# Kernel tuning notes

Measured on AMD Instinct MI355X. Metric: run time of the kernel, lower is better.

Reference implementation:

```python
"""Hybrid bidirectional encoder layer: Hymba-style parallel head groups (short gated convolution + grouped-query attention with QK-norm and 2-D axial rotary) sharing one input and one output projection, followed by a PEER product-key expert-retrieval channel mixer. 16 learned meta tokens are prepended to every sequence and dropped from the output.

Inputs:  x_prompt (BATCH, SEQ, D_MODEL), x_sample (DEC_BATCH, DEC_SEQ, D_MODEL), weights (leading DEPTH axis).
Outputs: (y_prompt (BATCH, SEQ, D_MODEL), y_sample (DEC_BATCH, DEC_SEQ, D_MODEL)).
"""
import jax, jax.numpy as jnp
from jax import lax

D_MODEL = 1024
BATCH = 16
SEQ = 2048
DEPTH = 1
DEC_BATCH = 8
DEC_SEQ = 2048

N_META = 16
GRID_W = 64
CONV_WIDTH = 512
CONV_GROUPS = 8
CONV_KERNEL = 3
N_HEADS = 8
N_KV_HEADS = 2
Q_PER_KV = N_HEADS // N_KV_HEADS
HEAD_DIM = 64
AXIS_DIM = HEAD_DIM // 2
ROPE_THETA = 10000.0
Q_BLOCK = 128
ATTN_WIDTH = N_HEADS * HEAD_DIM
KV_WIDTH = N_KV_HEADS * HEAD_DIM
MIX_WIDTH = CONV_WIDTH + ATTN_WIDTH
IN_WIDTH = 3 * CONV_WIDTH + ATTN_WIDTH + 2 * KV_WIDTH
IN_SPLITS = [CONV_WIDTH, 2 * CONV_WIDTH, 3 * CONV_WIDTH,
             3 * CONV_WIDTH + ATTN_WIDTH, 3 * CONV_WIDTH + ATTN_WIDTH + KV_WIDTH]
PEER_HEADS = 8
PEER_NKEYS = 128
PEER_EXPERTS = PEER_NKEYS * PEER_NKEYS
PEER_QDIM = 256
PEER_HALF = PEER_QDIM // 2
PEER_TOPK = 16
PEER_CHUNK = 256
EPS = 1e-6


def rmsnorm(x, g):
    x32 = x.astype(jnp.float32)
    y = x32 * lax.rsqrt(jnp.mean(x32 * x32, axis=-1, keepdims=True) + EPS)
    return (y * g.astype(jnp.float32)).astype(x.dtype)


def group_rmsnorm(x, g, n_groups):
    shp = x.shape
    x32 = x.astype(jnp.float32).reshape(shp[:-1] + (n_groups, shp[-1] // n_groups))
    y = x32 * lax.rsqrt(jnp.mean(x32 * x32, axis=-1, keepdims=True) + EPS)
    return (y.reshape(shp) * g.astype(jnp.float32)).astype(x.dtype)


def axial_rope_tables(n_tokens):
    rows = n_tokens // GRID_W
    row_ids = jnp.repeat(jnp.arange(rows, dtype=jnp.int32), GRID_W)
    col_ids = jnp.tile(jnp.arange(GRID_W, dtype=jnp.int32), rows)
    meta = jnp.zeros((N_META,), jnp.int32)
    row = jnp.concatenate([meta, row_ids]).astype(jnp.float32)
    col = jnp.concatenate([meta, col_ids]).astype(jnp.float32)
    freqs = ROPE_THETA ** (-jnp.arange(0, AXIS_DIM, 2, dtype=jnp.float32) / AXIS_DIM)
    ang_r = row[:, None] * freqs[None, :]
    ang_c = col[:, None] * freqs[None, :]
    return (jnp.cos(ang_r), jnp.sin(ang_r), jnp.cos(ang_c), jnp.sin(ang_c))


def _rotate(x, cos, sin):
    half = x.shape[-1] // 2
    x1, x2 = x[..., :half], x[..., half:]
    cos = cos[None, :, None, :]
    sin = sin[None, :, None, :]
    return jnp.concatenate([x1 * cos - x2 * sin, x2 * cos + x1 * sin], axis=-1)


def apply_axial_rope(x, tables):
    cos_r, sin_r, cos_c, sin_c = tables
    x32 = x.astype(jnp.float32)
    out = jnp.concatenate([_rotate(x32[..., :AXIS_DIM], cos_r, sin_r),
                           _rotate(x32[..., AXIS_DIM:], cos_c, sin_c)], axis=-1)
    return out.astype(x.dtype)


def attend_block(qb, k, v):
    s = jnp.einsum('bqgrd,bkgd->bgrqk', qb, k, preferred_element_type=jnp.float32) * (HEAD_DIM ** -0.5)
    p = jax.nn.softmax(s, axis=-1).astype(v.dtype)
    return jnp.einsum('bgrqk,bkgd->bqgrd', p, v)


def gqa_attention(q, k, v):
    Bx, L = q.shape[0], q.shape[1]
    n = L - N_META
    out_meta = attend_block(q[:, :N_META], k, v)
    q_real = q[:, N_META:].reshape(Bx, n // Q_BLOCK, Q_BLOCK, N_KV_HEADS, Q_PER_KV, HEAD_DIM)
    q_real = jnp.moveaxis(q_real, 1, 0)
    out_real = lax.map(lambda qb: attend_block(qb, k, v), q_real)
    out_real = jnp.moveaxis(out_real, 0, 1).reshape(Bx, n, N_KV_HEADS, Q_PER_KV, HEAD_DIM)
    return jnp.concatenate([out_meta, out_real], axis=1)


def depthwise_conv3(u, w):
    up = jnp.pad(u, ((0, 0), (1, 1), (0, 0)))
    return up[:, :-2] * w[0] + up[:, 1:-1] * w[1] + up[:, 2:] * w[2]


def peer_ffn(x, wq, subkeys, u_tab, v_tab):
    Bx, L, D = x.shape
    T = Bx * L
    xf = x.reshape(T, D)
    q = (xf @ wq).reshape(T, PEER_HEADS, 2, PEER_HALF)
    s = jnp.einsum('thpc,hpnc->thpn', q, subkeys, preferred_element_type=jnp.float32)
    sv, si = lax.top_k(s, PEER_TOPK)
    cand = (sv[..., 0, :, None] + sv[..., 1, None, :]).reshape(T, PEER_HEADS, PEER_TOPK * PEER_TOPK)
    cand_idx = (si[..., 0, :, None] * PEER_NKEYS + si[..., 1, None, :]).reshape(T, PEER_HEADS, PEER_TOPK * PEER_TOPK)
    cv, cp = lax.top_k(cand, PEER_TOPK)
    eidx = jnp.take_along_axis(cand_idx, cp, axis=-1)
    gates = jax.nn.softmax(cv, axis=-1).astype(x.dtype)
    pad = (-T) % PEER_CHUNK
    nc = (T + pad) // PEER_CHUNK
    xp = jnp.pad(xf, ((0, pad), (0, 0))).reshape(nc, PEER_CHUNK, D)
    ip = jnp.pad(eidx, ((0, pad), (0, 0), (0, 0))).reshape(nc, PEER_CHUNK, PEER_HEADS, PEER_TOPK)
    gp = jnp.pad(gates, ((0, pad), (0, 0), (0, 0))).reshape(nc, PEER_CHUNK, PEER_HEADS, PEER_TOPK)

    def chunk(args):
        xc, ic, gc = args
        uc = jnp.take(u_tab, ic, axis=0)
        a = jax.nn.gelu(jnp.einsum('thkd,td->thk', uc, xc), approximate=False) * gc
        vc = jnp.take(v_tab, ic, axis=0)
        return jnp.einsum('thk,thkd->td', a, vc)

    out = lax.map(chunk, (xp, ip, gp))
    return out.reshape(nc * PEER_CHUNK, D)[:T].reshape(Bx, L, D)


def layer(h, tables, norm_mix_g, w_in, conv_w, q_norm_g, k_norm_g, conv_out_g, attn_out_g,
          w_out, norm_ffn_g, peer_wq, peer_subkeys, peer_u, peer_v):
    Bx, L, _ = h.shape
    xn = rmsnorm(h, norm_mix_g)
    z = xn @ w_in
    gate_b, gate_c, hc, q, k, v = jnp.split(z, IN_SPLITS, axis=-1)
    y_conv = gate_b * depthwise_conv3(gate_c * hc, conv_w)
    y_conv = group_rmsnorm(y_conv, conv_out_g, CONV_GROUPS)
    q = rmsnorm(q.reshape(Bx, L, N_HEADS, HEAD_DIM), q_norm_g)
    k = rmsnorm(k.reshape(Bx, L, N_KV_HEADS, HEAD_DIM), k_norm_g)
    q = apply_axial_rope(q, tables).reshape(Bx, L, N_KV_HEADS, Q_PER_KV, HEAD_DIM)
    k = apply_axial_rope(k, tables)
    v = v.reshape(Bx, L, N_KV_HEADS, HEAD_DIM)
    y_attn = gqa_attention(q, k, v).reshape(Bx, L, ATTN_WIDTH)
    y_attn = group_rmsnorm(y_attn, attn_out_g, N_HEADS)
    h = h + jnp.concatenate([y_conv, y_attn], axis=-1) @ w_out
    h = h + peer_ffn(rmsnorm(h, norm_ffn_g), peer_wq, peer_subkeys, peer_u, peer_v)
    return h


def encode(x, meta_tokens, norm_mix_g, w_in, conv_w, q_norm_g, k_norm_g, conv_out_g, attn_out_g,
           w_out, norm_ffn_g, peer_wq, peer_subkeys, peer_u, peer_v):
    Bx, n, _ = x.shape
    meta = jnp.broadcast_to(meta_tokens.astype(x.dtype)[None], (Bx, N_META, D_MODEL))
    h = jnp.concatenate([meta, x], axis=1)
    tables = axial_rope_tables(n)
    for l in range(DEPTH):
        h = layer(h, tables, norm_mix_g[l], w_in[l], conv_w[l], q_norm_g[l], k_norm_g[l],
                  conv_out_g[l], attn_out_g[l], w_out[l], norm_ffn_g[l], peer_wq[l],
                  peer_subkeys[l], peer_u[l], peer_v[l])
    return h[:, N_META:]


def setup_inputs(seed: int = 0) -> dict:
    key = jax.random.key(seed)
    ks = jax.random.split(key, 16)
    nrm = jax.random.normal
    f32 = jnp.float32
    return {
        'x_prompt': nrm(ks[0], (BATCH, SEQ, D_MODEL), f32),
        'x_sample': nrm(ks[1], (DEC_BATCH, DEC_SEQ, D_MODEL), f32),
        'meta_tokens': nrm(ks[2], (N_META, D_MODEL), f32),
        'norm_mix_g': 1.0 + 0.05 * nrm(ks[3], (DEPTH, D_MODEL), f32),
        'w_in': nrm(ks[4], (DEPTH, D_MODEL, IN_WIDTH), f32) * D_MODEL ** -0.5,
        'conv_w': nrm(ks[5], (DEPTH, CONV_KERNEL, CONV_WIDTH), f32) * CONV_KERNEL ** -0.5,
        'q_norm_g': 1.0 + 0.05 * nrm(ks[6], (DEPTH, HEAD_DIM), f32),
        'k_norm_g': 1.0 + 0.05 * nrm(ks[7], (DEPTH, HEAD_DIM), f32),
        'conv_out_g': 1.0 + 0.05 * nrm(ks[8], (DEPTH, CONV_WIDTH), f32),
        'attn_out_g': 1.0 + 0.05 * nrm(ks[9], (DEPTH, ATTN_WIDTH), f32),
        'w_out': nrm(ks[10], (DEPTH, MIX_WIDTH, D_MODEL), f32) * MIX_WIDTH ** -0.5,
        'norm_ffn_g': 1.0 + 0.05 * nrm(ks[11], (DEPTH, D_MODEL), f32),
        'peer_wq': nrm(ks[12], (DEPTH, D_MODEL, PEER_HEADS * PEER_QDIM), f32) * D_MODEL ** -0.5,
        'peer_subkeys': nrm(ks[13], (DEPTH, PEER_HEADS, 2, PEER_NKEYS, PEER_HALF), f32) * PEER_HALF ** -0.5,
        'peer_u': nrm(ks[14], (DEPTH, PEER_EXPERTS, D_MODEL), f32) * D_MODEL ** -0.5,
        'peer_v': nrm(ks[15], (DEPTH, PEER_EXPERTS, D_MODEL), f32) * 0.25,
    }


def reference(x_prompt, x_sample, meta_tokens, norm_mix_g, w_in, conv_w, q_norm_g, k_norm_g,
              conv_out_g, attn_out_g, w_out, norm_ffn_g, peer_wq, peer_subkeys, peer_u, peer_v):
    y_prompt = encode(x_prompt, meta_tokens, norm_mix_g, w_in, conv_w, q_norm_g, k_norm_g,
                      conv_out_g, attn_out_g, w_out, norm_ffn_g, peer_wq, peer_subkeys, peer_u, peer_v)
    y_sample = encode(x_sample, meta_tokens, norm_mix_g, w_in, conv_w, q_norm_g, k_norm_g,
                      conv_out_g, attn_out_g, w_out, norm_ffn_g, peer_wq, peer_subkeys, peer_u, peer_v)
    return (y_prompt, y_sample)
```

## Files before the change

### kernel.hip

```cpp
#include <hip/hip_runtime.h>
#include <hip/hip_cooperative_groups.h>
#include <cstdint>
#include <cstdio>
namespace cg = cooperative_groups;

#ifndef MK_N_LAUNCHES
#define MK_N_LAUNCHES 1
#endif

typedef unsigned short bf16_t;
typedef short bf16x8 __attribute__((ext_vector_type(8)));
typedef float f32x4 __attribute__((ext_vector_type(4)));
typedef unsigned u32x4 __attribute__((ext_vector_type(4)));
typedef unsigned u32x2 __attribute__((ext_vector_type(2)));
#define LAS __attribute__((address_space(3)))

constexpr int NB = 24, NBP = 16, SEQ = 2048, DM = 1024, NTOK = NB * SEQ;
constexpr int NMETA = 16, INW = 2304, KROWS = 2112;
constexpr int NKEYS = SEQ + NMETA;
constexpr int PQ = 2048;
constexpr float EPS = 1e-6f;
constexpr float C2 = 0.125f * 1.4426950408889634f;
constexpr int NWAVES = 8, NTHR = 512;
constexpr int LDS_BYTES = 163840;
// ... 4 lines not shown
constexpr size_t WS_WIN = 1 * MiB;
constexpr size_t WS_WOUT = 6 * MiB;
constexpr size_t WS_WQ = 8 * MiB;
constexpr size_t WS_SUBK = 12 * MiB;
constexpr size_t WS_ZMETA = 12 * MiB + 512 * 1024;
constexpr size_t WS_ROPE = WS_ZMETA + 256 * 1024;
constexpr size_t WS_UT = 13 * MiB;
constexpr size_t WS_USC = 29 * MiB, WS_VSC = WS_USC + 64 * 1024;
constexpr size_t WS_SS = WS_USC + 256 * 1024;
constexpr size_t SLICE4 = (size_t)16384 * 128;
constexpr size_t WS_XA = 32 * MiB;
constexpr size_t WS_EI = WS_XA, WS_GT = WS_XA + 12 * MiB;
constexpr size_t WS_Z = 128 * MiB;
constexpr size_t WS_HB = WS_Z;
constexpr size_t WS_QP = WS_Z + 96 * MiB;
constexpr size_t WS_PB = WS_QP;
constexpr size_t WS_AB = WS_PB + (size_t)4 * 49152 * 128 * 4;
constexpr size_t WS_Q = 416 * MiB;
constexpr size_t WS_X8 = WS_Q;
constexpr size_t WS_KB = 464 * MiB;
constexpr size_t WS_VB = 477 * MiB;
constexpr size_t WS_END = 490 * MiB;
constexpr float X8SCALE = 8.0f;
constexpr float A8SCALE = 256.0f;

struct Args {
    const float* xp; const float* xs; const float* meta; const float* g_mix; const float* w_in; const float* conv_w;
    const float* qg; const float* kg; const float* conv_g; const float* attn_g; const float* w_out; const float* g_ffn;
    const float* wq; const float* subk; const float* pu; const float* pv;
    float* out; unsigned char* ws; int ph_lo, ph_hi;
};

__device__ __forceinline__ unsigned f2bf(float f) { unsigned u = __builtin_bit_cast(unsigned, f); return (u + 0x7fffu + ((u >> 16) & 1u)) >> 16; }
typedef float f32x2_pk __attribute__((ext_vector_type(2))); typedef __bf16 bf16x2_pk __attribute__((ext_vector_type(2)));
__device__ __forceinline__ unsigned pk2(float lo, float hi) { const f32x2_pk v = {lo, hi}; const bf16x2_pk b = __builtin_convertvector(v, bf16x2_pk); return __builtin_bit_cast(unsigned, b); }
__device__ __forceinline__ float bflo(unsigned w) { return __builtin_bit_cast(float, w << 16); }
__device__ __forceinline__ float bfhi(unsigned w) { return __builtin_bit_cast(float, w & 0xffff0000u); }
__device__ __forceinline__ float bf2f(bf16_t h) { return __builtin_bit_cast(float, (unsigned)h << 16); }
__device__ __forceinline__ void unpack8(u32x4 w, float* f) {
    f[0] = bflo(w.x); f[1] = bfhi(w.x); f[2] = bflo(w.y); f[3] = bfhi(w.y); f[4] = bflo(w.z); f[5] = bfhi(w.z); f[6] = bflo(w.w); f[7] = bfhi(w.w);
}
__device__ __forceinline__ u32x4 pack8(const float* f) { u32x4 w; w.x = pk2(f[0], f[1]); w.y = pk2(f[2], f[3]); w.z = pk2(f[4], f[5]); w.w = pk2(f[6], f[7]); return w; }
__device__ __forceinline__ float wave_sum(float v) {
#pragma unroll
    for (int o = 1; o < 64; o <<= 1) v += __shfl_xor(v, o);
    return v;
}
__device__ __forceinline__ float wave_max(float v) {
#pragma unroll
    for (int o = 1; o < 64; o <<= 1) v = fmaxf(v, __shfl_xor(v, o));
    return v;
}
__device__ __forceinline__ const float* xrow_ptr(const Args& a, int r) { return r < NBP * SEQ ? a.xp + (size_t)r * DM : a.xs + (size_t)(r - NBP * SEQ) * DM; }

__device__ __forceinline__ int permin(int n  ) {
    if (n >= 512 && n < 1536) { const int hc = (n - 512) >> 9, c = (n - 512) & 511; return 512 + (c >> 7) * 256 + hc * 128 + (c & 127); }
    if (n >= 1536 && n < 2048) { const int c = n - 1536, hh = c >> 6, half = (c >> 5) & 1; return 1536 + 256 * (hh >> 2) + 128 * half + 32 * (hh & 3) + (c & 31); }
    if (n >= 2048) { const int c = n - 2048, s = c >> 6, half = (c >> 5) & 1; return 2048 + 128 * half + 32 * s + (c & 31); }
    return n; }
__device__ __forceinline__ void p0_transpose_item(const float* W, int K, int N, bf16_t* WT, float* scr, int item, int lane, const float* gk = nullptr  , bool dperm = false) {
    const int nblk = N / 32, kb = item / nblk, nb = item % nblk, k0 = 64 * kb, n0 = 32 * nb, nd0 = dperm ? permin(n0) : n0;
#pragma unroll 8
    for (int i = 0; i < 32; ++i) { const int kk = 2 * i + (lane >> 5); scr[kk * 33 + (lane & 31)] = W[(size_t)(k0 + kk) * N + n0 + (lane & 31)] * (gk ? gk[k0 + kk] : 1.0f); }
    asm volatile("s_waitcnt lgkmcnt(0)" ::: "memory");
    const int c = lane & 7;
#pragma unroll
    for (int j = 0; j < 4; ++j) { const int n = (lane >> 3) + 8 * j; const float* s = scr + (8 * c) * 33 + n;
        u32x4 o; o.x = pk2(s[0 * 33], s[1 * 33]); o.y = pk2(s[2 * 33], s[3 * 33]); o.z = pk2(s[4 * 33], s[5 * 33]); o.w = pk2(s[6 * 33], s[7 * 33]);
        *(u32x4*)(WT + (size_t)(nd0 + n) * K + k0 + 8 * c) = o; }
    asm volatile("s_waitcnt lgkmcnt(0)" ::: "memory");
}
__device__ __forceinline__ void cast_region(const float* src, bf16_t* dst, size_t n, size_t gtid, size_t nthreads) {
    for (size_t i = gtid * 8; i < n; i += nthreads * 8) {
        const f32x4 a = *(const f32x4*)(src + i), b = *(const f32x4*)(src + i + 4);
        u32x4 o; o.x = pk2(a.x, a.y); o.y = pk2(a.z, a.w); o.z = pk2(b.x, b.y); o.w = pk2(b.z, b.w);
        *(u32x4*)(dst + i) = o;
    }
}
template <bool PERM64> __device__ __forceinline__ void table_fp4(const float* src, unsigned char* dst, float* scale, const float* gcol  , int gw, int NGW, int lane) {
    f32x4 v[4], vn[4], g[4];
#pragma unroll
    for (int j = 0; j < 4; ++j) g[j] = gcol ? *(const f32x4*)(gcol + lane * 16 + 4 * j) : (f32x4){1.f, 1.f, 1.f, 1.f};
    if (gw < 16384) {
#pragma unroll
        for (int j = 0; j < 4; ++j) v[j] = __builtin_nontemporal_load((const f32x4*)(src + (size_t)gw * DM + lane * 16 + 4 * j)); }
    for (int row = gw; row < 16384; row += NGW) {
        { const int rn = row + NGW < 16384 ? row + NGW : row;
#pragma unroll
          for (int j = 0; j < 4; ++j) vn[j] = __builtin_nontemporal_load((const f32x4*)(src + (size_t)rn * DM + lane * 16 + 4 * j)); }
        float m = 0.f;
#pragma unroll
        for (int j = 0; j < 4; ++j) { v[j] = v[j] * g[j]; m = fmaxf(fmaxf(m, fmaxf(fabsf(v[j].x), fabsf(v[j].y))), fmaxf(fabsf(v[j].z), fabsf(v[j].w))); }
// ... 49 lines not shown
        for (int r = 0; r < 16; ++r) red[(wave * 16 + r) * 64 + lane] = acc[r];
        __syncthreads();
        float* zmeta = (float*)(a.ws + WS_ZMETA);
        for (int o = tid; o < 1024; o += NTHR) { const int r = o >> 6, c = o & 63; float s = 0.f;
#pragma unroll
            for (int w = 0; w < 8; ++w) s += red[(w * 16 + r) * 64 + c];
            zmeta[r * INW + n0 + c] = s; }
        __syncthreads();
    }
    if (blockIdx.x == INW / 64) {
        float* rope = (float*)(a.ws + WS_ROPE);
        for (int i = tid; i < 64 * 16; i += NTHR) { const int pos = i >> 4, f = i & 15;
            const float freq = exp2f(-(float)f * (13.287712379549449f / 16.0f)); const float rev = (float)pos * freq * 0.15915494309189535f; const float fr = rev - floorf(rev);
            rope[2 * i] = __builtin_amdgcn_cosf(fr); rope[2 * i + 1] = __builtin_amdgcn_sinf(fr); }
    }
    if ((int)blockIdx.x > INW / 64 || G <= INW / 64 + 1) {
        float* scr = ldsf + wave * (64 * 33);
        constexpr int I_IN = (DM / 64) * (INW / 32), I_OUT = (DM / 64) * (DM / 32), I_WQ = (DM / 64) * (PQ / 32);
        const int first = (G <= INW / 64 + 1) ? 0 : INW / 64 + 1, nw = (G - first) * NWAVES;
        for (int it = ((int)blockIdx.x - first) * NWAVES + wave; it < I_IN + I_OUT + I_WQ; it += nw) {
            int r = it;
            if (r < I_IN) { p0_transpose_item(a.w_in, DM, INW, (bf16_t*)(a.ws + WS_WIN), scr, r, lane, nullptr, true); continue; } r -= I_IN;
            if (r < I_OUT) { p0_transpose_item(a.w_out, DM, DM, (bf16_t*)(a.ws + WS_WOUT), scr, r, lane); continue; } r -= I_OUT;
            p0_transpose_item(a.wq, DM, PQ, (bf16_t*)(a.ws + WS_WQ), scr, r, lane, a.g_ffn);
        }
    }
    {
        const size_t gtid = (size_t)blockIdx.x * NTHR + tid, nth = (size_t)G * NTHR;
        cast_region(a.subk, (bf16_t*)(a.ws + WS_SUBK), (size_t)16 * 128 * 128, gtid, nth);
        for (size_t i = gtid; i < (size_t)NTOK; i += nth) ((float*)(a.ws + WS_SS))[i] = 0.f;
    }
    {
        bf16_t* XA = (bf16_t*)(a.ws + WS_XA);
        f32x4 g[4], v[4], vn[4];
#pragma unroll
        for (int j = 0; j < 4; ++j) g[j] = *(const f32x4*)(a.g_mix + (lane + 64 * j) * 4);
        if (gw < NTOK) { const float* xr = xrow_ptr(a, gw);
#pragma unroll
            for (int j = 0; j < 4; ++j) v[j] = __builtin_nontemporal_load((const f32x4*)(xr + (lane + 64 * j) * 4)); }
        for (int r = gw; r < NTOK; r += NGW) {
            { const float* xn = xrow_ptr(a, r + NGW < NTOK ? r + NGW : r);
#pragma unroll
              for (int j = 0; j < 4; ++j) vn[j] = __builtin_nontemporal_load((const f32x4*)(xn + (lane + 64 * j) * 4)); }
            float ss = 0.f;
#pragma unroll
            for (int j = 0; j < 4; ++j) ss += v[j].x * v[j].x + v[j].y * v[j].y + v[j].z * v[j].z + v[j].w * v[j].w;
            const float rstd = 1.0f / sqrtf(wave_sum(ss) * (1.0f / DM) + EPS);
// ... 359 lines not shown
    rows16_load(wA, Ts, loff, mA); REC_LOAD(rA, TCL(t_beg));
    pm_load(mA, EIDX, TCL(t_beg + 2 * NWQ), seg);
    for (int t = t_beg; t < t_end; t += 2 * NWQ) {
        SCHED_FENCE();
        rows16_load(wB, Ts, loff, mB); REC_LOAD(rB, TCL(t + NWQ)); pm_load(mB, EIDX, TCL(t + 3 * NWQ), seg);
        SCHED_FENCE();
        v_token(wA, rA, vl, oscale, lane, a.out + (size_t)t * DM + s4 * 256, do_store);
        SCHED_FENCE();
        rows16_load(wA, Ts, loff, mA); REC_LOAD(rA, TCL(t + 2 * NWQ)); pm_load(mA, EIDX, TCL(t + 4 * NWQ), seg);
        SCHED_FENCE();
        if (t + NWQ < t_end) v_token(wB, rB, vl, oscale, lane, a.out + (size_t)(t + NWQ) * DM + s4 * 256, do_store);
    }
#undef REC_LOAD
#undef TCL
#undef PEER_GEOM
}

namespace pg8 {
#define PG8_LAS __attribute__((address_space(3)))
typedef unsigned short bf16_t;
typedef short bf16x8 __attribute__((ext_vector_type(8)));
typedef float f32x4 __attribute__((ext_vector_type(4)));
typedef unsigned u32x4 __attribute__((ext_vector_type(4)));
constexpr int BM = 256, BK = 64, HALF = 128, HTB = HALF * BK * 2  , STAGE_BYTES = 8 * HTB, NXCD = 8, WGM = 8;

__host__ __device__ __forceinline__ int lds_byte(int r, int c) { const int st = (r >> 4) * 2 + (c >> 5), rr = r & 15, cc = c & 31, ob = rr * 64 + cc * 2; return st * 1024 + (ob ^ (((ob >> 9) & 1) << 5)); }
__host__ __device__ __forceinline__ void stage_rc(int b, int& R, int& C) { const int st = b / 1024, sb = b % 1024, swz = sb ^ (((sb >> 9) & 1) << 5); R = (st >> 1) * 16 + swz / 64; C = (st & 1) * 32 + (swz % 64) / 2; }
__host__ __device__ __forceinline__ int perm32(int rho) { const int n = rho >> 4, i = rho & 15; return 8 * (i >> 2) + 4 * n + (i & 3); }

struct Unit { int pm, pn; };
struct Gemm { const bf16_t* A; const bf16_t* Bt; int M, N, K; };

struct StaticOrder {
    int nM, nN, nwg, G, c;
    __host__ __device__ void init(int M, int N, int G_, int c_) { nM = M / BM; nN = N / BM; nwg = nM * nN; G = G_; c = c_; }
    __host__ __device__ bool next(int i, Unit& u) const {
        const long L = (long)i * G + c; if (L >= nwg) return false;
        int wgid = (int)L; { const int q = nwg / NXCD, r = nwg % NXCD, xcd = wgid % NXCD, off = wgid / NXCD; wgid = (xcd < r ? xcd * (q + 1) : r * (q + 1) + (xcd - r) * q) + off; }
        const int nig = WGM * nN, gid = wgid / nig, fm = gid * WGM, gsz = (nM - fm) < WGM ? (nM - fm) : WGM;
        u.pm = fm + ((wgid % nig) % gsz); u.pn = (wgid % nig) / gsz; return true;
    }
    __device__ __forceinline__ void a_ready(const Unit&) const {}
    __device__ __forceinline__ void done(const Unit&) const {}
};


// ... 49 lines not shown
            for (int e = 0; e < 8; ++e) { g0[e] = qg[8 * fq + e] * C2; g1[e] = qg[32 + 8 * fq + e] * C2; }
            const int hh = 4 * (pn - 6) + wc;
#pragma unroll
            for (int ai = 0; ai < 2; ++ai)
#pragma unroll
                for (int m = 0; m < 4; ++m) { const int r = row0 + ai * HALF + m * 16;
                    head_row<true>(acc[ai][0][m][0], acc[ai][0][m][1], acc[ai][1][m][0], acc[ai][1][m][1], g0, g1, r & 2047, fq, QB + (size_t)r * 512 + hh * 64 + 8 * fq); }
        } else {
            float g0[8], g1[8];
#pragma unroll
            for (int e = 0; e < 8; ++e) { g0[e] = kg[8 * fq + e]; g1[e] = kg[32 + 8 * fq + e]; }
            const int g = wc & 1;
#pragma unroll
            for (int ai = 0; ai < 2; ++ai)
#pragma unroll
                for (int m = 0; m < 4; ++m) { const int r = row0 + ai * HALF + m * 16, b = r >> 11, t = r & 2047; const size_t krow = ((size_t)(b * 2 + g) * KROWS + t) * 64 + 8 * fq;
                    if (wc < 2) head_row<true>(acc[ai][0][m][0], acc[ai][0][m][1], acc[ai][1][m][0], acc[ai][1][m][1], g0, g1, t, fq, KB + krow);
                    else head_row<false>(acc[ai][0][m][0], acc[ai][0][m][1], acc[ai][1][m][0], acc[ai][1][m][1], g0, g1, t, fq, VB + krow); }
        }
    }
};
struct EpiBf16 {
    static constexpr bool PERM = true, AFTER_DRAIN = false;
    bf16_t* O; int ldc;
    __device__ __forceinline__ void operator()(const f32x4 (&acc)[2][2][4][2], const Unit& u, int wr, int wc, int fr, int fq) const {
        const int row0 = u.pm * BM + wr * 64 + fr; const int col0 = u.pn * BM + wc * 32 + 8 * fq;
#pragma unroll
        for (int ai = 0; ai < 2; ++ai)
#pragma unroll
            for (int m = 0; m < 4; ++m) { bf16_t* rowp = O + (size_t)(row0 + ai * HALF + m * 16) * ldc + col0;
#pragma unroll
                for (int bj = 0; bj < 2; ++bj) { const f32x4 v0 = acc[ai][bj][m][0], v1 = acc[ai][bj][m][1];
                    u32x4 w; w.x = cvt_pk_bf16(v0[0], v0[1]); w.y = cvt_pk_bf16(v0[2], v0[3]); w.z = cvt_pk_bf16(v1[0], v1[1]); w.w = cvt_pk_bf16(v1[2], v1[3]);
                    *(u32x4*)(rowp + bj * HALF) = w; } }
    }
};
struct EpiResidNorm {
    static constexpr bool PERM = true, AFTER_DRAIN = false;
    const float* xp; const float* xs; float* out; int split_row; bf16_t* hb; unsigned char* h8; float* ss; float x8scale;
    __device__ __forceinline__ const float* xrow(int r, int col0) const { return (r < split_row ? xp + (size_t)r * 1024 : xs + (size_t)(r - split_row) * 1024) + col0; }
    __device__ __forceinline__ void operator()(const f32x4 (&acc)[2][2][4][2], const Unit& u, int wr, int wc, int fr, int fq) const {
        const int col0 = u.pn * BM + wc * 32 + 8 * fq, rbase = u.pm * BM + wr * 64 + fr;
        f32x4 xv[4][2][2];
#pragma unroll
        for (int m = 0; m < 4; ++m) { const float* xr = xrow(rbase + m * 16, col0);
#pragma unroll
            for (int bj = 0; bj < 2; ++bj) { xv[m][bj][0] = *(const f32x4*)(xr + bj * HALF); xv[m][bj][1] = *(const f32x4*)(xr + bj * HALF + 4); } }
#pragma unroll
        for (int ai = 0; ai < 2; ++ai)
#pragma unroll
            for (int m = 0; m < 4; ++m) { const int r = rbase + ai * HALF + m * 16;
                bf16_t* brow = hb + (size_t)r * 1024 + col0; unsigned char* qrow = h8 + (size_t)r * 1024 + col0; float s = 0.f;
                f32x4 h[2][2];
#pragma unroll
                for (int bj = 0; bj < 2; ++bj) { h[bj][0] = xv[m][bj][0] + acc[ai][bj][m][0]; h[bj][1] = xv[m][bj][1] + acc[ai][bj][m][1]; }
// ... 8 lines not shown
                    *(u32x2*)(qrow + bj * HALF) = (u32x2){w0, w1};
                    s += ((h0[0] * h0[0] + h0[1] * h0[1]) + (h0[2] * h0[2] + h0[3] * h0[3])) + ((h1[0] * h1[0] + h1[1] * h1[1]) + (h1[2] * h1[2] + h1[3] * h1[3])); }
                s += __shfl_xor(s, 16); s += __shfl_xor(s, 32);
                if (fq == 0) atomicAdd(ss + r, s); }
    }
};
struct EpiResid {
    static constexpr bool PERM = false, AFTER_DRAIN = false;
    const float* xp; const float* xs; float* out; int split_row;
    __device__ __forceinline__ void operator()(const f32x4 (&acc)[2][2][4][2], const Unit& u, int wr, int wc, int fr, int fq) const {
        const int col0 = u.pn * BM + wc * 32 + 4 * fq;
#pragma unroll
        for (int ai = 0; ai < 2; ++ai)
#pragma unroll
            for (int m = 0; m < 4; ++m) { const int r = u.pm * BM + ai * HALF + wr * 64 + m * 16 + fr;
                const float* xr = (r < split_row ? xp + (size_t)r * 1024 : xs + (size_t)(r - split_row) * 1024) + col0; float* orow = out + (size_t)r * 1024 + col0;
#pragma unroll
                for (int bj = 0; bj < 2; ++bj)
#pragma unroll
                    for (int n = 0; n < 2; ++n) { const f32x4 bs = *(const f32x4*)(xr + bj * HALF + n * 16); *(f32x4*)(orow + bj * HALF + n * 16) = bs + acc[ai][bj][m][n]; } }
    }
};

template <class Epi, class Sched, bool ALIGN_EPI = false, bool SP2 = false>
__device__ __forceinline__ void gemm_phase(PG8_LAS unsigned char* lds, const Gemm g, const Sched& S, const Epi& E) {
    const int tid = threadIdx.x, wid = __builtin_amdgcn_readfirstlane(tid >> 6), lane = tid & 63, wr = wid >> 2, wc = wid & 3, fr = lane & 15, fq = lane >> 4;
    const int K = g.K, nt = K / BK;
    unsigned voffA[2], voffB[2];
#pragma unroll
    for (int i = 0; i < 2; ++i) { int R, C; stage_rc(tid * 16 + i * 8192, R, C); const int Rb = Epi::PERM ? ((R & ~31) + perm32(R & 31)) : R;
        voffA[i] = (unsigned)(R * K + C) * 2u; voffB[i] = (unsigned)(Rb * K + C) * 2u; }
    const size_t kstep = (size_t)(BK * 2);
    const size_t hstep = (size_t)HALF * K * 2;
    const size_t tstep = 2 * hstep;
    const unsigned ldsw = (unsigned)wid * 1024u;
    const int aoff = lds_byte(wr * 64 + fr, fq * 8), boff = lds_byte(wc * 32 + fr, fq * 8);
#define PG8_SA(b, h) (((b) * 2 + (h)) * HTB)
#define PG8_SB(b, h) ((4 + (b) * 2 + (h)) * HTB)
#define PG8_STAGE(bufoff, gbase, voff) do { _Pragma("unroll") for (int _i = 0; _i < 2; ++_i) \
        __builtin_amdgcn_global_load_lds((const unsigned*)((const char*)(gbase) + (voff)[_i]), (PG8_LAS unsigned*)(lds + (bufoff) + ldsw + _i * 8192), 16, 0, 0); } while (0)
#define PG8_LDA(dst, b, h) do { _Pragma("unroll") for (int m = 0; m < 4; ++m) _Pragma("unroll") for (int k = 0; k < 2; ++k) dst[m][k] = *(const PG8_LAS bf16x8*)(lds + PG8_SA(b, h) + aoff + m * 2048 + k * 1024); } while (0)
#define PG8_LDB(dst, b, h) do { _Pragma("unroll") for (int n = 0; n < 2; ++n) _Pragma("unroll") for (int k = 0; k < 2; ++k) dst[n][k] = *(const PG8_LAS bf16x8*)(lds + PG8_SB(b, h) + boff + n * 2048 + k * 1024); } while (0)
#define PG8_MMA(ai, bj, At, Bt) do { __builtin_amdgcn_s_setprio(1); _Pragma("unroll") for (int m = 0; m < 4; ++m) _Pragma("unroll") for (int n = 0; n < 2; ++n) _Pragma("unroll") for (int k = 0; k < 2; ++k) \
        acc[ai][bj][m][n] = __builtin_amdgcn_mfma_f32_16x16x32_bf16(Bt[n][k], At[m][k], acc[ai][bj][m][n], 0, 0, 0); __builtin_amdgcn_s_setprio(0); } while (0)
#define PG8_WAIT_V(n) asm volatile("s_waitcnt vmcnt(" #n ")" ::: "memory")
#define PG8_WAIT_L(n) asm volatile("s_waitcnt lgkmcnt(" #n ")" ::: "memory")
#define PG8_BAR __builtin_amdgcn_s_barrier()
#define PG8_SCHED __builtin_amdgcn_sched_barrier(0)
    Unit cur, nxt; int ui = 0;
    if (!S.next(0, cur)) return;
    f32x4 acc[2][2][4][2];
#pragma unroll
    for (int a = 0; a < 2; ++a)
#pragma unroll
        for (int b = 0; b < 2; ++b)
#pragma unroll
            for (int m = 0; m < 4; ++m)
#pragma unroll
                for (int n = 0; n < 2; ++n) acc[a][b][m][n] = (f32x4){0.f, 0.f, 0.f, 0.f};
    bf16x8 At[4][2], B0[2][2], B1[2][2];
    const char* cA = (const char*)g.A + (size_t)cur.pm * tstep; const char* cB = (const char*)g.Bt + (size_t)cur.pn * tstep;
    S.a_ready(cur);
    if constexpr (SP2) {
        PG8_STAGE(PG8_SB(0, 0), cB, voffB); PG8_STAGE(PG8_SB(0, 1), cB + hstep, voffB); PG8_STAGE(PG8_SA(0, 0), cA, voffA); PG8_STAGE(PG8_SA(0, 1), cA + hstep, voffA);
        if (wr == 1) PG8_BAR;
        PG8_WAIT_V(2); PG8_BAR;
        PG8_STAGE(PG8_SB(1, 0), cB + kstep, voffB); PG8_STAGE(PG8_SA(1, 0), cA + kstep, voffA); PG8_STAGE(PG8_SB(1, 1), cB + hstep + kstep, voffB);
        PG8_WAIT_V(6); PG8_BAR;
    } else {
        PG8_STAGE(PG8_SB(0, 0), cB, voffB); PG8_STAGE(PG8_SA(0, 0), cA, voffA); PG8_STAGE(PG8_SB(0, 1), cB + hstep, voffB); PG8_STAGE(PG8_SA(0, 1), cA + hstep, voffA);
        if (wr == 1) PG8_BAR;
        PG8_WAIT_V(4); PG8_BAR;
        PG8_STAGE(PG8_SB(1, 0), cB + kstep, voffB); PG8_STAGE(PG8_SA(1, 0), cA + kstep, voffA); PG8_STAGE(PG8_SB(1, 1), cB + hstep + kstep, voffB);
        PG8_WAIT_V(6); PG8_BAR;
    }
    for (;;) {
        const bool has_next = S.next(ui + 1, nxt);
        const char* nA = has_next ? (const char*)g.A + (size_t)nxt.pm * tstep : cA; const char* nB = has_next ? (const char*)g.Bt + (size_t)nxt.pn * tstep : cB;
        for (int t = 0; t < nt; t += 2) {
            const bool last = (t == nt - 2);
            const char* a1 = cA + (size_t)(t + 1) * kstep;
            const char* a2 = last ? nA : cA + (size_t)(t + 2) * kstep; const char* b2 = last ? nB : cB + (size_t)(t + 2) * kstep;
            const char* a3 = a2 + kstep; const char* b3 = b2 + kstep;
            if (last && has_next) S.a_ready(nxt);
            if constexpr (SP2) {
            PG8_LDB(B0, 0, 0); PG8_LDB(B1, 0, 1); PG8_SCHED; PG8_LDA(At, 0, 0); PG8_STAGE(PG8_SA(1, 1), a1 + hstep, voffA);
            PG8_WAIT_V(8); PG8_WAIT_L(0); PG8_BAR; PG8_MMA(0, 0, At, B0); PG8_MMA(0, 1, At, B1); PG8_BAR; PG8_SCHED;
            PG8_LDA(At, 0, 1); PG8_STAGE(PG8_SB(0, 0), b2, voffB); PG8_STAGE(PG8_SB(0, 1), b2 + hstep, voffB); PG8_STAGE(PG8_SA(0, 0), a2, voffA);
            PG8_WAIT_V(8); PG8_WAIT_L(0); PG8_BAR; PG8_MMA(1, 0, At, B0); PG8_MMA(1, 1, At, B1); PG8_BAR; PG8_SCHED;
            PG8_LDB(B0, 1, 0); PG8_LDB(B1, 1, 1); PG8_SCHED; PG8_LDA(At, 1, 0); PG8_STAGE(PG8_SA(0, 1), a2 + hstep, voffA);
            PG8_WAIT_V(8); PG8_WAIT_L(0); PG8_BAR; PG8_MMA(0, 0, At, B0); PG8_MMA(0, 1, At, B1); PG8_BAR; PG8_SCHED;
            PG8_LDA(At, 1, 1); PG8_STAGE(PG8_SB(1, 0), b3, voffB); PG8_STAGE(PG8_SB(1, 1), b3 + hstep, voffB); PG8_STAGE(PG8_SA(1, 0), a3, voffA);
            PG8_WAIT_V(8); PG8_WAIT_L(0); PG8_BAR; PG8_MMA(1, 0, At, B0); PG8_MMA(1, 1, At, B1); PG8_BAR; PG8_SCHED;
            } else {
            PG8_LDB(B0, 0, 0); PG8_SCHED; PG8_LDA(At, 0, 0); PG8_STAGE(PG8_SA(1, 1), a1 + hstep, voffA);
            PG8_WAIT_L(8); PG8_BAR; PG8_WAIT_L(0); PG8_MMA(0, 0, At, B0); PG8_BAR; PG8_SCHED;
            PG8_LDB(B1, 0, 1); PG8_STAGE(PG8_SB(0, 0), b2, voffB);
            PG8_BAR; PG8_WAIT_L(0); PG8_MMA(0, 1, At, B1); PG8_BAR;
            PG8_LDA(At, 0, 1); PG8_STAGE(PG8_SA(0, 0), a2, voffA);
            PG8_BAR; PG8_WAIT_L(0); PG8_MMA(1, 0, At, B0); PG8_BAR; PG8_SCHED;
            PG8_STAGE(PG8_SB(0, 1), b2 + hstep, voffB);
            PG8_WAIT_V(6); PG8_BAR; PG8_MMA(1, 1, At, B1); PG8_BAR;
            PG8_LDB(B0, 1, 0); PG8_SCHED; PG8_LDA(At, 1, 0); PG8_STAGE(PG8_SA(0, 1), a2 + hstep, voffA);
            PG8_WAIT_L(8); PG8_BAR; PG8_WAIT_L(0); PG8_MMA(0, 0, At, B0); PG8_BAR; PG8_SCHED;
            PG8_LDB(B1, 1, 1); PG8_STAGE(PG8_SB(1, 0), b3, voffB);
            PG8_BAR; PG8_WAIT_L(0); PG8_MMA(0, 1, At, B1); PG8_BAR;
            PG8_LDA(At, 1, 1); PG8_STAGE(PG8_SA(1, 0), a3, voffA);
            PG8_BAR; PG8_WAIT_L(0); PG8_MMA(1, 0, At, B0); PG8_BAR; PG8_SCHED;
            PG8_STAGE(PG8_SB(1, 1), b3 + hstep, voffB);
            PG8_WAIT_V(6); PG8_BAR; PG8_MMA(1, 1, At, B1); PG8_BAR;
            }
        }
        if constexpr (ALIGN_EPI) { if (wr == 0) PG8_BAR; }
        if constexpr (!Epi::AFTER_DRAIN) { E(acc, cur, wr, wc, fr, fq); S.done(cur); }
        if (!has_next) break;
#pragma unroll
        for (int a = 0; a < 2; ++a)
#pragma unroll
            for (int b = 0; b < 2; ++b)
#pragma unroll
                for (int m = 0; m < 4; ++m)
#pragma unroll
                    for (int n = 0; n < 2; ++n) acc[a][b][m][n] = (f32x4){0.f, 0.f, 0.f, 0.f};
        cur = nxt; cA = nA; cB = nB; ++ui;
        if constexpr (ALIGN_EPI) { if (wr == 1) PG8_BAR; }
    }
    PG8_WAIT_V(0);
    if constexpr (!ALIGN_EPI) { if (wr == 0) PG8_BAR; }
    PG8_BAR;
    if constexpr (Epi::AFTER_DRAIN) { E.fused(acc, cur, wr, wc, fr, fq, lds, wid, lane); S.done(cur); }
#undef PG8_SA
#undef PG8_SB
#undef PG8_STAGE
#undef PG8_LDA
#undef PG8_LDB
#undef PG8_MMA
#undef PG8_WAIT_V
#undef PG8_WAIT_L
#undef PG8_BAR
#undef PG8_SCHED
}
}


#include <hip/hip_bf16.h>
#include <cmath>
// ... 319 lines not shown
    if (tid < 16) MISC[tid] = 0u;
    __syncthreads();
    (void)xcd_barrier_post((unsigned*)(a.ws + WS_CTL) + 4096, MISC);
#define IN(k) (lo <= (k) && (k) < hi)
#ifndef PROBE_X2
#define PROBE_X2 -1
#endif
#define REP(k) for (int rep_ = 0; rep_ < ((k) == PROBE_X2 ? 2 : 1); ++rep_)
#define SEAM(k) do { if (IN(k) && IN((k) + 1)) { if (lo > 1000) grid.sync();   { XcdBarrier bar_; bar_.bar = (unsigned*)(a.ws + WS_CTL) + 4096; bar_.x = xb_xcc_id(); bar_.st = MISC; xcd_barrier(bar_); } } } while (0)
    if (IN(0)) REP(0) { p0_prologue(a, lds, tid, lane, wave); } SEAM(0);
    if (IN(1)) REP(1) { pg8::Gemm g{(const bf16_t*)(a.ws + WS_XA), (const bf16_t*)(a.ws + WS_WIN), NTOK, INW, DM}; pg8::StaticOrder S; S.init(NTOK, INW, G, (int)blockIdx.x);
        pg8::EpiInProj E{(bf16_t*)(a.ws + WS_Z), (bf16_t*)(a.ws + WS_Q), (bf16_t*)(a.ws + WS_KB), (bf16_t*)(a.ws + WS_VB), (const float*)(a.ws + WS_ROPE), a.qg, a.kg};
        kv_meta_rows(a, lane, gw, NGW);
        pg8::gemm_phase<pg8::EpiInProj, pg8::StaticOrder, true, true>((LAS unsigned char*)lds, g, S, E); } SEAM(1);
    if (IN(3)) REP(3) { const attn_body::AttnTensors AT{(const attn_body::bf16*)(a.ws + WS_Q), (const attn_body::bf16*)(a.ws + WS_KB), (const attn_body::bf16*)(a.ws + WS_VB), (attn_body::bf16*)(a.ws + WS_XA) + 512, a.attn_g};
        const attn_body::StaticOrder S(G, (int)blockIdx.x);
        auto side = [&]() { p2_pass(a, lane, gw, NGW);
            table_fp4<false>(a.pu, a.ws + WS_UT, (float*)(a.ws + WS_USC), a.g_ffn, gw, NGW, lane);
            table_fp4<true>(a.pv, a.ws + WS_UT + 4 * SLICE4, (float*)(a.ws + WS_VSC), nullptr, gw, NGW, lane); __syncthreads(); };
        attn_body::attn_phase<attn_body::StaticOrder>((char*)lds, AT, S, (int)((blockIdx.x >> 3) * 6) >> 5, side); } SEAM(3);
    if (IN(4)) REP(4) { pg8::Gemm g{(const bf16_t*)(a.ws + WS_XA), (const bf16_t*)(a.ws + WS_WOUT), NTOK, DM, DM}; pg8::StaticOrder S; S.init(NTOK, DM, G, (int)blockIdx.x);
        pg8::EpiResidNorm E{a.xp, a.xs, a.out, NBP * SEQ, (bf16_t*)(a.ws + WS_HB), a.ws + WS_X8, (float*)(a.ws + WS_SS), X8SCALE};
        pg8::gemm_phase<pg8::EpiResidNorm, pg8::StaticOrder, true, true>((LAS unsigned char*)lds, g, S, E); } SEAM(4);
    if (IN(6)) REP(6) { pg8::Gemm g{(const bf16_t*)(a.ws + WS_HB), (const bf16_t*)(a.ws + WS_WQ), NTOK, PQ, DM}; pg8::StaticOrder S; S.init(NTOK, PQ, G, (int)blockIdx.x);
        pg8::EpiBf16 E{(bf16_t*)(a.ws + WS_QP), PQ};
        pg8::gemm_phase<pg8::EpiBf16, pg8::StaticOrder, true, true>((LAS unsigned char*)lds, g, S, E); } SEAM(6);
    if (IN(7)) REP(7) { p7_topk(a, lds, tid, lane, wave); __syncthreads(); } SEAM(7);
    if (IN(8)) REP(8) { p8a_u(a, lane, wave); } SEAM(8);
    if (IN(9)) REP(9) { p8c_combine(a, lds, tid); __syncthreads(); } SEAM(9);
    if (IN(10)) REP(10) { p8b_v(a, lds, lane, wave, rep_ == ((10 == PROBE_X2) ? 1 : 0)); }
#undef IN
#undef SEAM
}

extern "C" void kernel_launch(void* const* d_in, const int* in_sizes, int n_in, void* d_out, int out_size, void* d_ws, size_t ws_size, hipStream_t stream) {
    static int grid = 0;
    if (grid == 0) {
        if (n_in != 16 || out_size != NTOK * DM || ws_size < WS_END) { fprintf(stderr, "kernel_launch: unexpected shapes (n_in %d out %d ws %zu)\n", n_in, out_size, ws_size); grid = -1; return; }
        int dev = 0, cus = 0, per_cu = 0;
        (void)hipGetDevice(&dev); (void)hipDeviceGetAttribute(&cus, hipDeviceAttributeMultiprocessorCount, dev);
        (void)hipFuncSetAttribute((const void*)enc_fwd, hipFuncAttributeMaxDynamicSharedMemorySize, LDS_BYTES);
        (void)hipOccupancyMaxActiveBlocksPerMultiprocessor(&per_cu, (const void*)enc_fwd, NTHR, LDS_BYTES);
        if (per_cu < 1) { fprintf(stderr, "kernel_launch: occupancy query says %d blocks/CU\n", per_cu); per_cu = 1; }
        (void)hipGetLastError();
        grid = cus * 1;
    }
    if (grid < 0) return;
    (void)hipMemsetAsync((char*)d_ws + WS_CTL, 0, 64 * 1024, stream);
    Args a{};
// ... 13 lines not shown
```

Before: 1.449 ms.

## Run PEER query projection GEMM in FP8 using scaled MFMA

The PEER query projection weights are now transposed and quantized to FP8 with a fixed scale, and the GEMM reads the FP8 activations already written by the residual-norm epilogue (WS_X8). The GEMM template gains an FP8 path that uses the 16x16x128 scaled MFMA, treating the K dimension as half in bf16 units, and the epilogue rescales by the inverse of both quantization scales. This halves the operand bytes and doubles MFMA throughput per instruction for this GEMM. In exchange it adds quantization error on the query scores that feed top-k expert selection, plus nop padding around the epilogue for hazard safety.

```diff
diff --git a/kernel.hip b/kernel.hip
--- a/kernel.hip
+++ b/kernel.hip
@@ -50,6 +50,7 @@
 constexpr size_t WS_VB = 477 * MiB;
 constexpr size_t WS_END = 490 * MiB;
 constexpr float X8SCALE = 8.0f;
+constexpr float WQSCALE = 64.0f;
 constexpr float A8SCALE = 256.0f;
 
 struct Args {
@@ -96,6 +97,19 @@
     for (int j = 0; j < 4; ++j) { const int n = (lane >> 3) + 8 * j; const float* s = scr + (8 * c) * 33 + n;
         u32x4 o; o.x = pk2(s[0 * 33], s[1 * 33]); o.y = pk2(s[2 * 33], s[3 * 33]); o.z = pk2(s[4 * 33], s[5 * 33]); o.w = pk2(s[6 * 33], s[7 * 33]);
         *(u32x4*)(WT + (size_t)(nd0 + n) * K + k0 + 8 * c) = o; }
+    asm volatile("s_waitcnt lgkmcnt(0)" ::: "memory");
+}
+__device__ __forceinline__ void p0_transpose_item_fp8(const float* W, int K, int N, unsigned char* WT, float* scr, int item, int lane, const float* gk, float wscale) {
+    const int nblk = N / 32, kb = item / nblk, nb = item % nblk, k0 = 64 * kb, n0 = 32 * nb;
+#pragma unroll 8
+    for (int i = 0; i < 32; ++i) { const int kk = 2 * i + (lane >> 5); scr[kk * 33 + (lane & 31)] = W[(size_t)(k0 + kk) * N + n0 + (lane & 31)] * (gk[k0 + kk] * wscale); }
+    asm volatile("s_waitcnt lgkmcnt(0)" ::: "memory");
+    const int c = lane & 7;
+#pragma unroll
+    for (int j = 0; j < 4; ++j) { const int n = (lane >> 3) + 8 * j; const float* s = scr + (8 * c) * 33 + n;
+        unsigned w0 = (unsigned)__builtin_amdgcn_cvt_pk_fp8_f32(s[0 * 33], s[1 * 33], 0, false); w0 = (unsigned)__builtin_amdgcn_cvt_pk_fp8_f32(s[2 * 33], s[3 * 33], (int)w0, true);
+        unsigned w1 = (unsigned)__builtin_amdgcn_cvt_pk_fp8_f32(s[4 * 33], s[5 * 33], 0, false); w1 = (unsigned)__builtin_amdgcn_cvt_pk_fp8_f32(s[6 * 33], s[7 * 33], (int)w1, true);
+        *(u32x2*)(WT + (size_t)(n0 + n) * K + k0 + 8 * c) = (u32x2){w0, w1}; }
     asm volatile("s_waitcnt lgkmcnt(0)" ::: "memory");
 }
 __device__ __forceinline__ void cast_region(const float* src, bf16_t* dst, size_t n, size_t gtid, size_t nthreads) {
@@ -191,7 +205,7 @@
             int r = it;
             if (r < I_IN) { p0_transpose_item(a.w_in, DM, INW, (bf16_t*)(a.ws + WS_WIN), scr, r, lane, nullptr, true); continue; } r -= I_IN;
             if (r < I_OUT) { p0_transpose_item(a.w_out, DM, DM, (bf16_t*)(a.ws + WS_WOUT), scr, r, lane); continue; } r -= I_OUT;
-            p0_transpose_item(a.wq, DM, PQ, (bf16_t*)(a.ws + WS_WQ), scr, r, lane, a.g_ffn);
+            p0_transpose_item_fp8(a.wq, DM, PQ, a.ws + WS_WQ, scr, r, lane, a.g_ffn, WQSCALE);
         }
     }
     {
@@ -597,6 +611,7 @@
 typedef short bf16x8 __attribute__((ext_vector_type(8)));
 typedef float f32x4 __attribute__((ext_vector_type(4)));
 typedef unsigned u32x4 __attribute__((ext_vector_type(4)));
+typedef int v4i_t __attribute__((ext_vector_type(4))); typedef int v8i_t __attribute__((ext_vector_type(8)));
 constexpr int BM = 256, BK = 64, HALF = 128, HTB = HALF * BK * 2  , STAGE_BYTES = 8 * HTB, NXCD = 8, WGM = 8;
 
 __host__ __device__ __forceinline__ int lds_byte(int r, int c) { const int st = (r >> 4) * 2 + (c >> 5), rr = r & 15, cc = c & 31, ob = rr * 64 + cc * 2; return st * 1024 + (ob ^ (((ob >> 9) & 1) << 5)); }
@@ -692,7 +707,7 @@
 };
 struct EpiBf16 {
     static constexpr bool PERM = true, AFTER_DRAIN = false;
-    bf16_t* O; int ldc;
+    bf16_t* O; int ldc; float scale;
     __device__ __forceinline__ void operator()(const f32x4 (&acc)[2][2][4][2], const Unit& u, int wr, int wc, int fr, int fq) const {
         const int row0 = u.pm * BM + wr * 64 + fr; const int col0 = u.pn * BM + wc * 32 + 8 * fq;
 #pragma unroll
@@ -700,7 +715,7 @@
 #pragma unroll
             for (int m = 0; m < 4; ++m) { bf16_t* rowp = O + (size_t)(row0 + ai * HALF + m * 16) * ldc + col0;
 #pragma unroll
-                for (int bj = 0; bj < 2; ++bj) { const f32x4 v0 = acc[ai][bj][m][0], v1 = acc[ai][bj][m][1];
+                for (int bj = 0; bj < 2; ++bj) { const f32x4 v0 = acc[ai][bj][m][0] * scale, v1 = acc[ai][bj][m][1] * scale;
                     u32x4 w; w.x = cvt_pk_bf16(v0[0], v0[1]); w.y = cvt_pk_bf16(v0[2], v0[3]); w.z = cvt_pk_bf16(v1[0], v1[1]); w.w = cvt_pk_bf16(v1[2], v1[3]);
                     *(u32x4*)(rowp + bj * HALF) = w; } }
     }
@@ -755,7 +770,7 @@
     }
 };
 
-template <class Epi, class Sched, bool ALIGN_EPI = false, bool SP2 = false>
+template <class Epi, class Sched, bool ALIGN_EPI = false, bool SP2 = false, bool FP8 = false>
 __device__ __forceinline__ void gemm_phase(PG8_LAS unsigned char* lds, const Gemm g, const Sched& S, const Epi& E) {
     const int tid = threadIdx.x, wid = __builtin_amdgcn_readfirstlane(tid >> 6), lane = tid & 63, wr = wid >> 2, wc = wid & 3, fr = lane & 15, fq = lane >> 4;
     const int K = g.K, nt = K / BK;
@@ -772,10 +787,13 @@
 #define PG8_SB(b, h) ((4 + (b) * 2 + (h)) * HTB)
 #define PG8_STAGE(bufoff, gbase, voff) do { _Pragma("unroll") for (int _i = 0; _i < 2; ++_i) \
         __builtin_amdgcn_global_load_lds((const unsigned*)((const char*)(gbase) + (voff)[_i]), (PG8_LAS unsigned*)(lds + (bufoff) + ldsw + _i * 8192), 16, 0, 0); } while (0)
-#define PG8_LDA(dst, b, h) do { _Pragma("unroll") for (int m = 0; m < 4; ++m) _Pragma("unroll") for (int k = 0; k < 2; ++k) dst[m][k] = *(const PG8_LAS bf16x8*)(lds + PG8_SA(b, h) + aoff + m * 2048 + k * 1024); } while (0)
-#define PG8_LDB(dst, b, h) do { _Pragma("unroll") for (int n = 0; n < 2; ++n) _Pragma("unroll") for (int k = 0; k < 2; ++k) dst[n][k] = *(const PG8_LAS bf16x8*)(lds + PG8_SB(b, h) + boff + n * 2048 + k * 1024); } while (0)
-#define PG8_MMA(ai, bj, At, Bt) do { __builtin_amdgcn_s_setprio(1); _Pragma("unroll") for (int m = 0; m < 4; ++m) _Pragma("unroll") for (int n = 0; n < 2; ++n) _Pragma("unroll") for (int k = 0; k < 2; ++k) \
-        acc[ai][bj][m][n] = __builtin_amdgcn_mfma_f32_16x16x32_bf16(Bt[n][k], At[m][k], acc[ai][bj][m][n], 0, 0, 0); __builtin_amdgcn_s_setprio(0); } while (0)
+#define PG8_LDA(dst, b, h) do { if constexpr (FP8) { _Pragma("unroll") for (int m = 0; m < 4; ++m) dst##8[m] = __builtin_shufflevector(*(const PG8_LAS v4i_t*)(lds + PG8_SA(b, h) + aoff + m * 2048), *(const PG8_LAS v4i_t*)(lds + PG8_SA(b, h) + aoff + m * 2048 + 1024), 0, 1, 2, 3, 4, 5, 6, 7); } \
+        else { _Pragma("unroll") for (int m = 0; m < 4; ++m) _Pragma("unroll") for (int k = 0; k < 2; ++k) dst[m][k] = *(const PG8_LAS bf16x8*)(lds + PG8_SA(b, h) + aoff + m * 2048 + k * 1024); } } while (0)
+#define PG8_LDB(dst, b, h) do { if constexpr (FP8) { _Pragma("unroll") for (int n = 0; n < 2; ++n) dst##8[n] = __builtin_shufflevector(*(const PG8_LAS v4i_t*)(lds + PG8_SB(b, h) + boff + n * 2048), *(const PG8_LAS v4i_t*)(lds + PG8_SB(b, h) + boff + n * 2048 + 1024), 0, 1, 2, 3, 4, 5, 6, 7); } \
+        else { _Pragma("unroll") for (int n = 0; n < 2; ++n) _Pragma("unroll") for (int k = 0; k < 2; ++k) dst[n][k] = *(const PG8_LAS bf16x8*)(lds + PG8_SB(b, h) + boff + n * 2048 + k * 1024); } } while (0)
+#define PG8_MMA(ai, bj, At, Bt) do { __builtin_amdgcn_s_setprio(1); _Pragma("unroll") for (int m = 0; m < 4; ++m) _Pragma("unroll") for (int n = 0; n < 2; ++n) { \
+        if constexpr (FP8) { asm volatile("v_mfma_scale_f32_16x16x128_f8f6f4 %0, %1, %2, %0, %3, %3 op_sel_hi:[0,0,0]" : "+v"(acc[ai][bj][m][n]) : "v"(Bt##8[n]), "v"(At##8[m]), "v"(mfma_one)); } \
+        else { _Pragma("unroll") for (int k = 0; k < 2; ++k) acc[ai][bj][m][n] = __builtin_amdgcn_mfma_f32_16x16x32_bf16(Bt[n][k], At[m][k], acc[ai][bj][m][n], 0, 0, 0); } } __builtin_amdgcn_s_setprio(0); } while (0)
 #define PG8_WAIT_V(n) asm volatile("s_waitcnt vmcnt(" #n ")" ::: "memory")
 #define PG8_WAIT_L(n) asm volatile("s_waitcnt lgkmcnt(" #n ")" ::: "memory")
 #define PG8_BAR __builtin_amdgcn_s_barrier()
@@ -791,7 +809,8 @@
             for (int m = 0; m < 4; ++m)
 #pragma unroll
                 for (int n = 0; n < 2; ++n) acc[a][b][m][n] = (f32x4){0.f, 0.f, 0.f, 0.f};
-    bf16x8 At[4][2], B0[2][2], B1[2][2];
+    const int mfma_one = 0x7F7F7F7F;
+    bf16x8 At[4][2], B0[2][2], B1[2][2]; v8i_t At8[4], B08[2], B18[2];
     const char* cA = (const char*)g.A + (size_t)cur.pm * tstep; const char* cB = (const char*)g.Bt + (size_t)cur.pn * tstep;
     S.a_ready(cur);
     if constexpr (SP2) {
@@ -810,6 +829,7 @@
     for (;;) {
         const bool has_next = S.next(ui + 1, nxt);
         const char* nA = has_next ? (const char*)g.A + (size_t)nxt.pm * tstep : cA; const char* nB = has_next ? (const char*)g.Bt + (size_t)nxt.pn * tstep : cB;
+#pragma nounroll
         for (int t = 0; t < nt; t += 2) {
             const bool last = (t == nt - 2);
             const char* a1 = cA + (size_t)(t + 1) * kstep;
@@ -845,6 +865,7 @@
             }
         }
         if constexpr (ALIGN_EPI) { if (wr == 0) PG8_BAR; }
+        if constexpr (FP8) asm volatile("s_nop 15\n\ts_nop 15" ::: "memory");
         if constexpr (!Epi::AFTER_DRAIN) { E(acc, cur, wr, wc, fr, fq); S.done(cur); }
         if (!has_next) break;
 #pragma unroll
@@ -855,6 +876,7 @@
                 for (int m = 0; m < 4; ++m)
 #pragma unroll
                     for (int n = 0; n < 2; ++n) acc[a][b][m][n] = (f32x4){0.f, 0.f, 0.f, 0.f};
+        if constexpr (FP8) asm volatile("s_nop 7" ::: "memory");
         cur = nxt; cA = nA; cB = nB; ++ui;
         if constexpr (ALIGN_EPI) { if (wr == 1) PG8_BAR; }
     }
@@ -1220,9 +1242,9 @@
     if (IN(4)) REP(4) { pg8::Gemm g{(const bf16_t*)(a.ws + WS_XA), (const bf16_t*)(a.ws + WS_WOUT), NTOK, DM, DM}; pg8::StaticOrder S; S.init(NTOK, DM, G, (int)blockIdx.x);
         pg8::EpiResidNorm E{a.xp, a.xs, a.out, NBP * SEQ, (bf16_t*)(a.ws + WS_HB), a.ws + WS_X8, (float*)(a.ws + WS_SS), X8SCALE};
         pg8::gemm_phase<pg8::EpiResidNorm, pg8::StaticOrder, true, true>((LAS unsigned char*)lds, g, S, E); } SEAM(4);
-    if (IN(6)) REP(6) { pg8::Gemm g{(const bf16_t*)(a.ws + WS_HB), (const bf16_t*)(a.ws + WS_WQ), NTOK, PQ, DM}; pg8::StaticOrder S; S.init(NTOK, PQ, G, (int)blockIdx.x);
-        pg8::EpiBf16 E{(bf16_t*)(a.ws + WS_QP), PQ};
-        pg8::gemm_phase<pg8::EpiBf16, pg8::StaticOrder, true, true>((LAS unsigned char*)lds, g, S, E); } SEAM(6);
+    if (IN(6)) REP(6) { pg8::Gemm g{(const bf16_t*)(a.ws + WS_X8), (const bf16_t*)(a.ws + WS_WQ), NTOK, PQ, DM / 2}; pg8::StaticOrder S; S.init(NTOK, PQ, G, (int)blockIdx.x);
+        pg8::EpiBf16 E{(bf16_t*)(a.ws + WS_QP), PQ, 1.0f / (X8SCALE * WQSCALE)};
+        pg8::gemm_phase<pg8::EpiBf16, pg8::StaticOrder, true, true, true>((LAS unsigned char*)lds, g, S, E); } SEAM(6);
     if (IN(7)) REP(7) { p7_topk(a, lds, tid, lane, wave); __syncthreads(); } SEAM(7);
     if (IN(8)) REP(8) { p8a_u(a, lane, wave); } SEAM(8);
     if (IN(9)) REP(9) { p8c_combine(a, lds, tid); __syncthreads(); } SEAM(9);
```

After: 1.385 ms. 4.4% less time.
